# Optimization experiments

Hardware: AMD Instinct MI355X
Metric: run time of the kernel (lower is better)

Reference implementation:

```python
"""Hybrid bidirectional encoder trunk: DEPTH layers, each laid out as
  macaron half-step SwiGLU FFN -> parallel-branch token mixing (MLA + bidirectional GLA,
  merged by per-channel sigmoid gates, one output projection) -> macaron half-step SwiGLU FFN.
Every sub-layer uses sandwich RMSNorm: pre-norm on its input and post-norm on its output,
and the post-norm output is what gets added to the residual.
The same parameter arrays process two request groups:
  x_prompt (BATCH, SEQ, D_MODEL)          -> y_prompt (BATCH, SEQ, D_MODEL)
  x_sample (DEC_BATCH, DEC_SEQ, D_MODEL)  -> y_sample (DEC_BATCH, DEC_SEQ, D_MODEL)
"""
import jax, jax.numpy as jnp
from jax import lax
import numpy as np

D_MODEL = 1024
BATCH = 1
SEQ = 16384
DEPTH = 4
DEC_BATCH = 2
DEC_SEQ = 16384

MLA_HEADS = 8
NOPE_DIM = 64
ROPE_DIM = 32
QK_DIM = NOPE_DIM + ROPE_DIM
MLA_V_DIM = 64
Q_LORA = 256
KV_LORA = 128
MLA_WIDTH = MLA_HEADS * MLA_V_DIM
ROPE_THETA = 10000.0
Q_BLOCK = 128
GLA_HEADS = 4
GLA_KEY = D_MODEL // 2
GLA_VAL = D_MODEL
GLA_DK = GLA_KEY // GLA_HEADS
GLA_DV = GLA_VAL // GLA_HEADS
GATE_RANK = 16
GATE_NORM = 16.0
CHUNK = 64
D_FF = 2816
EPS = 1e-6
P_IN = Q_LORA + KV_LORA + ROPE_DIM + 2 * GLA_KEY + GLA_VAL + 2 * GATE_RANK + GLA_VAL + 2 * D_MODEL


def _rmsnorm(x, g):
    xf = x.astype(jnp.float32)
    y = xf * lax.rsqrt(jnp.mean(xf * xf, axis=-1, keepdims=True) + EPS)
    return (y * g.astype(jnp.float32)).astype(x.dtype)


def _swiglu(u, w_in, w_out):
    a, b = jnp.split(u @ w_in, 2, axis=-1)
    return (jax.nn.silu(a) * b) @ w_out


def _rope_tables(s):
    inv_freq = 1.0 / (ROPE_THETA ** (jnp.arange(0, ROPE_DIM, 2, dtype=jnp.float32) / ROPE_DIM))
    ang = jnp.arange(s, dtype=jnp.float32)[:, None] * inv_freq[None, :]
    return jnp.cos(ang)[:, None, :], jnp.sin(ang)[:, None, :]


def _rope(x, cos, sin):
    half = ROPE_DIM // 2
    c, s = cos.astype(x.dtype), sin.astype(x.dtype)
    x1, x2 = x[..., :half], x[..., half:]
    return jnp.concatenate([x1 * c - x2 * s, x2 * c + x1 * s], axis=-1)


def _mla(cq, ckv, kpe, q_norm_g, w_uq, kv_norm_g, w_ukv):
    b, s, _ = cq.shape
    cos, sin = _rope_tables(s)
    q = (_rmsnorm(cq, q_norm_g) @ w_uq).reshape(b, s, MLA_HEADS, QK_DIM)
    q = jnp.concatenate([q[..., :NOPE_DIM], _rope(q[..., NOPE_DIM:], cos, sin)], axis=-1)
    kv = (_rmsnorm(ckv, kv_norm_g) @ w_ukv).reshape(b, s, MLA_HEADS, NOPE_DIM + MLA_V_DIM)
    k_nope, v = kv[..., :NOPE_DIM], kv[..., NOPE_DIM:]
    k_pe = _rope(kpe[:, :, None, :], cos, sin)
    k = jnp.concatenate([k_nope, jnp.broadcast_to(k_pe, (b, s, MLA_HEADS, ROPE_DIM))], axis=-1)
    scale = QK_DIM ** -0.5
    nq = s // Q_BLOCK
    qb = q.reshape(b, nq, Q_BLOCK, MLA_HEADS, QK_DIM).transpose(1, 0, 2, 3, 4)

    def attend(q_blk):
        sc = jnp.einsum('bqhd,bkhd->bhqk', q_blk, k).astype(jnp.float32) * scale
        p = jax.nn.softmax(sc, axis=-1).astype(v.dtype)
        return jnp.einsum('bhqk,bkhd->bqhd', p, v)

    o = lax.map(attend, qb)
    return o.transpose(1, 0, 2, 3, 4).reshape(b, s, MLA_WIDTH)


def _gla_chunked(q, k, v, g):
    b, s, h, dk = q.shape
    dv = v.shape[-1]
    n = s // CHUNK
    to_c = lambda t: t.reshape(b, n, CHUNK, h, t.shape[-1]).transpose(0, 3, 1, 2, 4)
    q, k, v, g = to_c(q), to_c(k), to_c(v), to_c(g)
    cb = jnp.cumsum(g, axis=3)
    cb_last = cb[:, :, :, -1:, :]
    q_t = q * jnp.exp(cb)
    k_t = k * jnp.exp(-cb)
    k_s = k * jnp.exp(cb_last - cb)
    mask = jnp.tril(jnp.ones((CHUNK, CHUNK), dtype=bool))
    att = jnp.where(mask, jnp.einsum('bhncd,bhned->bhnce', q_t, k_t), 0.0)
    o_intra = jnp.einsum('bhnce,bhnev->bhncv', att, v)
    u = jnp.einsum('bhncd,bhncv->bhndv', k_s, v)
    decay = jnp.exp(cb_last[:, :, :, 0, :])

    def step(state, inp):
        d, uc = inp
        return d[..., None] * state + uc, state

    init = jnp.zeros((b, h, dk, dv), jnp.float32)
    _, s_prev = lax.scan(step, init, (jnp.moveaxis(decay, 2, 0), jnp.moveaxis(u, 2, 0)))
    s_prev = jnp.moveaxis(s_prev, 0, 2)
    o = o_intra + jnp.einsum('bhncd,bhndv->bhncv', q_t, s_prev)
    return o.transpose(0, 2, 3, 1, 4).reshape(b, s, h, dv)


def _gla(gq, gk, gv, ga, gog, wa2_f, ba_f, wa2_b, ba_b, norm_g):
    b, s, _ = gq.shape
    f32 = jnp.float32
    q = gq.reshape(b, s, GLA_HEADS, GLA_DK).astype(f32) * (GLA_DK ** -0.5)
    k = gk.reshape(b, s, GLA_HEADS, GLA_DK).astype(f32)
    v = gv.reshape(b, s, GLA_HEADS, GLA_DV).astype(f32)
    ga_f, ga_b = ga[..., :GATE_RANK], ga[..., GATE_RANK:]
    g_f = (jax.nn.log_sigmoid((ga_f @ wa2_f + ba_f).astype(f32)) / GATE_NORM).reshape(b, s, GLA_HEADS, GLA_DK)
    g_b = (jax.nn.log_sigmoid((ga_b @ wa2_b + ba_b).astype(f32)) / GATE_NORM).reshape(b, s, GLA_HEADS, GLA_DK)
    fl = lambda t: jnp.flip(t, axis=1)
    o = _gla_chunked(q, k, v, g_f) + fl(_gla_chunked(fl(q), fl(k), fl(v), fl(g_b)))
    o = _rmsnorm(o, norm_g)
    o = o * jax.nn.silu(gog.reshape(b, s, GLA_HEADS, GLA_DV).astype(f32))
    return o.reshape(b, s, GLA_VAL).astype(gq.dtype)


def _split_in(z):
    sizes = (Q_LORA, KV_LORA, ROPE_DIM, GLA_KEY, GLA_KEY, GLA_VAL, 2 * GATE_RANK, GLA_VAL, 2 * D_MODEL)
    idx = np.cumsum(sizes)[:-1].tolist()
    return jnp.split(z, idx, axis=-1)


def _trunk(x, ffn1_pre_g, ffn1_w_in, ffn1_w_out, ffn1_post_g, mix_pre_g, w_in,
           q_norm_g, w_uq, kv_norm_g, w_ukv, w_oa, gla_wa2_f, gla_ba_f, gla_wa2_b, gla_ba_b,
           gla_norm_g, w_ob, w_out, mix_post_g, ffn2_pre_g, ffn2_w_in, ffn2_w_out, ffn2_post_g):
    for l in range(DEPTH):
        x = x + 0.5 * _rmsnorm(_swiglu(_rmsnorm(x, ffn1_pre_g[l]), ffn1_w_in[l], ffn1_w_out[l]), ffn1_post_g[l])
        u = _rmsnorm(x, mix_pre_g[l])
        cq, ckv, kpe, gq, gk, gv, ga, gog, bg = _split_in(u @ w_in[l])
        o_a = _mla(cq, ckv, kpe, q_norm_g[l], w_uq[l], kv_norm_g[l], w_ukv[l]) @ w_oa[l]
        o_b = _gla(gq, gk, gv, ga, gog, gla_wa2_f[l], gla_ba_f[l], gla_wa2_b[l], gla_ba_b[l], gla_norm_g[l]) @ w_ob[l]
        gate = jax.nn.sigmoid(bg)
        merged = gate[..., :D_MODEL] * o_a + gate[..., D_MODEL:] * o_b
        x = x + _rmsnorm(merged @ w_out[l], mix_post_g[l])
        x = x + 0.5 * _rmsnorm(_swiglu(_rmsnorm(x, ffn2_pre_g[l]), ffn2_w_in[l], ffn2_w_out[l]), ffn2_post_g[l])
    return x


def setup_inputs(seed: int = 0) -> dict:
    key = jax.random.key(seed)
    ks = iter(jax.random.split(key, 32))
    nrm = lambda shape, fan_in: jax.random.normal(next(ks), shape, jnp.float32) * (fan_in ** -0.5)
    gain = lambda n: 1.0 + 0.05 * jax.random.normal(next(ks), (DEPTH, n), jnp.float32)
    bias = lambda n: 0.01 * jax.random.normal(next(ks), (DEPTH, n), jnp.float32)
    return {
        "x_prompt": jax.random.normal(next(ks), (BATCH, SEQ, D_MODEL), jnp.float32),
        "x_sample": jax.random.normal(next(ks), (DEC_BATCH, DEC_SEQ, D_MODEL), jnp.float32),
        "ffn1_pre_g": gain(D_MODEL),
        "ffn1_w_in": nrm((DEPTH, D_MODEL, 2 * D_FF), D_MODEL),
        "ffn1_w_out": nrm((DEPTH, D_FF, D_MODEL), D_FF),
        "ffn1_post_g": gain(D_MODEL),
        "mix_pre_g": gain(D_MODEL),
        "w_in": nrm((DEPTH, D_MODEL, P_IN), D_MODEL),
        "q_norm_g": gain(Q_LORA),
        "w_uq": nrm((DEPTH, Q_LORA, MLA_HEADS * QK_DIM), Q_LORA),
        "kv_norm_g": gain(KV_LORA),
        "w_ukv": nrm((DEPTH, KV_LORA, MLA_HEADS * (NOPE_DIM + MLA_V_DIM)), KV_LORA),
        "w_oa": nrm((DEPTH, MLA_WIDTH, D_MODEL), MLA_WIDTH),
        "gla_wa2_f": nrm((DEPTH, GATE_RANK, GLA_KEY), GATE_RANK),
        "gla_ba_f": bias(GLA_KEY),
        "gla_wa2_b": nrm((DEPTH, GATE_RANK, GLA_KEY), GATE_RANK),
        "gla_ba_b": bias(GLA_KEY),
        "gla_norm_g": gain(GLA_DV),
        "w_ob": nrm((DEPTH, GLA_VAL, D_MODEL), GLA_VAL),
        "w_out": nrm((DEPTH, D_MODEL, D_MODEL), D_MODEL),
        "mix_post_g": gain(D_MODEL),
        "ffn2_pre_g": gain(D_MODEL),
        "ffn2_w_in": nrm((DEPTH, D_MODEL, 2 * D_FF), D_MODEL),
        "ffn2_w_out": nrm((DEPTH, D_FF, D_MODEL), D_FF),
        "ffn2_post_g": gain(D_MODEL),
    }


def reference(x_prompt, x_sample, ffn1_pre_g, ffn1_w_in, ffn1_w_out, ffn1_post_g, mix_pre_g, w_in,
              q_norm_g, w_uq, kv_norm_g, w_ukv, w_oa, gla_wa2_f, gla_ba_f, gla_wa2_b, gla_ba_b,
              gla_norm_g, w_ob, w_out, mix_post_g, ffn2_pre_g, ffn2_w_in, ffn2_w_out, ffn2_post_g):
    y_prompt = _trunk(x_prompt, ffn1_pre_g, ffn1_w_in, ffn1_w_out, ffn1_post_g, mix_pre_g, w_in,
                      q_norm_g, w_uq, kv_norm_g, w_ukv, w_oa, gla_wa2_f, gla_ba_f, gla_wa2_b, gla_ba_b,
                      gla_norm_g, w_ob, w_out, mix_post_g, ffn2_pre_g, ffn2_w_in, ffn2_w_out, ffn2_post_g)
    y_sample = _trunk(x_sample, ffn1_pre_g, ffn1_w_in, ffn1_w_out, ffn1_post_g, mix_pre_g, w_in,
                      q_norm_g, w_uq, kv_norm_g, w_ukv, w_oa, gla_wa2_f, gla_ba_f, gla_wa2_b, gla_ba_b,
                      gla_norm_g, w_ob, w_out, mix_post_g, ffn2_pre_g, ffn2_w_in, ffn2_w_out, ffn2_post_g)
    return (y_prompt, y_sample)
```

## Files before the change

### kernel.hip

```cpp
#include <hip/hip_runtime.h>
#include <hip/hip_cooperative_groups.h>
#include <cstdio>
namespace cg = cooperative_groups;

typedef unsigned short u16;
typedef short bf16x8 __attribute__((ext_vector_type(8)));
typedef short s16x4 __attribute__((ext_vector_type(4)));
typedef float f32x16 __attribute__((ext_vector_type(16)));
typedef __bf16 bf2_t __attribute__((ext_vector_type(2)));
typedef float f2_t __attribute__((ext_vector_type(2)));
typedef unsigned u32x4 __attribute__((ext_vector_type(4)));
#define DI __device__ __forceinline__
#define MFMA(a, b, c) __builtin_amdgcn_mfma_f32_32x32x16_bf16((a), (b), (c), 0, 0, 0)

constexpr int SEQ = 16384;
constexpr int NSEQ = 3;
constexpr int MALL = SEQ * NSEQ;
constexpr int DM = 1024;
constexpr int DFF = 2816;
constexpr int NFF2 = 5632;
constexpr int PIN = 5568;
constexpr int ZLD = 5632;
constexpr int Z_CQ = 0, Z_CKV = 256, Z_KPE = 384, Z_GQ = 416, Z_GK = 928, Z_GV = 1440, Z_GA = 2464, Z_GOG = 2496, Z_BG = 3520;
constexpr float EPS = 1e-6f;
// ... 116 lines not shown
            asm volatile("s_waitcnt vmcnt(0)" ::: "memory");
            const unsigned og = xb_add(&bar[XB_TOP], 1u);
            const unsigned tg = og / nx;
            if (og + 1u == (tg + 1u) * nx) xb_add(&bar[XB_TOPGEN], 1u);
            else XB_SPIN(xb_ld(&bar[XB_TOPGEN]) == tg, bar);
            __builtin_amdgcn_fence(__ATOMIC_ACQUIRE, "agent");
            xb_add(&bar[XB_XGEN(bx_)], 1u);
            asm volatile("s_waitcnt vmcnt(0)" ::: "memory");
        } else {
            XB_SPIN(xb_ld(&bar[XB_XGEN(bx_)]) == gen, bar);
            __builtin_amdgcn_fence(__ATOMIC_ACQUIRE, "agent");
            asm volatile("s_waitcnt vmcnt(0)" ::: "memory");
        }
    }
    __syncthreads();
}

constexpr int LROW = 72;
constexpr int GEMM_LDS = 2 * 128 * LROW * 2;

struct Acc { f32x16 a[4][2]; };

DI void acc_zero(Acc& c) {
#pragma unroll
  for (int i = 0; i < 4; ++i)
#pragma unroll
    for (int j = 0; j < 2; ++j)
#pragma unroll
      for (int k = 0; k < 16; ++k) c.a[i][j][k] = 0.f;
}

DI void gll16(const u16* g, char* l) {
  __builtin_amdgcn_global_load_lds((const __attribute__((address_space(1))) unsigned*)g,
                                   (__attribute__((address_space(3))) unsigned*)l, 16, 0, 0);
}
DI void gemm_kloop(const u16* __restrict__ A, int lda, const u16* __restrict__ B, int ldb, int K, u16* smem, Acc& c) {
  const int t = opaque_tid();
  const int lane = t & 63, w = t >> 6, r = lane & 31, h = lane >> 5;
  const int wm = w >> 1, wn = w & 1;
  char* lds = (char*)smem;
  const int nk = K >> 5;
  const int row0 = t >> 2, c0 = t & 3;
  const int sw0 = (c0 ^ ((row0 >> 2) & 3)) * 8;
  const u16* ga0 = A + (size_t)row0 * lda + sw0;
  const u16* gb0 = B + (size_t)row0 * ldb + sw0;
  const size_t a64 = (size_t)64 * lda, b64 = (size_t)64 * ldb;
  const int loff = t * 16;
#define GEMM_ISSUE(kt_, st_)                                         \
  do {                                                               \
    const int kk_ = ((kt_) < nk ? (kt_) : (nk - 1)) * 32;            \
    char* sp_ = lds + (st_) * 24576 + loff;                          \
    gll16(ga0 + kk_, sp_);                                           \
    gll16(ga0 + a64 + kk_, sp_ + 4096);                              \
    gll16(ga0 + 2 * a64 + kk_, sp_ + 8192);                          \
    gll16(ga0 + 3 * a64 + kk_, sp_ + 12288);                         \
    gll16(gb0 + kk_, sp_ + 16384);                                   \
    gll16(gb0 + b64 + kk_, sp_ + 20480);                             \
  } while (0)
  __syncthreads();
  GEMM_ISSUE(0, 0);
  GEMM_ISSUE(1, 1);
  const int fsw = (r >> 2) & 3;
  const int aoff = (wm * 128 + r) * 64, boff = 16384 + (wn * 64 + r) * 64;
  int scur = 0, snext = 2;
  for (int kt = 0; kt < nk; ++kt) {
    asm volatile("s_waitcnt vmcnt(6)" ::: "memory");
    __builtin_amdgcn_s_barrier();
    asm volatile("" ::: "memory");
    GEMM_ISSUE(kt + 2, snext);
    __builtin_amdgcn_sched_barrier(0);
    const char* st = lds + scur * 24576;
#pragma unroll
    for (int ks = 0; ks < 2; ++ks) {
      const int q = ((ks * 2 + h) ^ fsw) * 16;
      bf16x8 fa[4], fb[2];
#pragma unroll
      for (int i = 0; i < 4; ++i) fa[i] = *(const bf16x8*)(st + aoff + i * 2048 + q);
#pragma unroll
      for (int i = 0; i < 2; ++i) fb[i] = *(const bf16x8*)(st + boff + i * 2048 + q);
#pragma unroll
      for (int i = 0; i < 4; ++i)
#pragma unroll
        for (int j = 0; j < 2; ++j) c.a[i][j] = MFMA(fa[i], fb[j], c.a[i][j]);
    }
    __builtin_amdgcn_sched_barrier(0);
    snext = scur;
    scur = (scur == 2) ? 0 : scur + 1;
  }
  asm volatile("s_waitcnt vmcnt(0)" ::: "memory");
  __builtin_amdgcn_s_barrier();
  asm volatile("" ::: "memory");
#undef GEMM_ISSUE
}

DI void row_scales(const u16* __restrict__ base, int ld, int K, float* sc, int NR) {
  const int t = opaque_tid();
  const int row = (NR == 256) ? t : (t >> 1);
  const int part = (NR == 256) ? 0 : (t & 1);
  const int len = (NR == 256) ? K : (K / 2);
  const u16* p = base + (size_t)row * ld + part * len;
  float ss = 0.f;
  for (int i = 0; i < len / 8; ++i) {
    u32x4 v = *(const u32x4*)(p + i * 8);
#pragma unroll
    for (int j = 0; j < 4; ++j) { float a = bflo(v[j]), b = bfhi(v[j]); ss += a * a + b * b; }
  }
  if (NR != 256) ss += __shfl_xor(ss, 1);
  if (part == 0) sc[row] = rsqrtf(ss / (float)K + EPS);
}


template <int NI, class V, class R>
DI void epi_store(u16* smem, V val, R rowfn) {
  const int t = opaque_tid();
  const int lane = t & 63, w = t >> 6, r = lane & 31, h = lane >> 5;
  char* reg = (char*)smem + w * 18432;
#pragma unroll
  for (int mi = 0; mi < 4; ++mi)
#pragma unroll
    for (int ni = 0; ni < NI; ++ni)
#pragma unroll
      for (int i = 0; i < 16; ++i)
        *(u16*)(reg + (mi * 32 + crow(i, h)) * 144 + (ni * 32 + r) * 2) = f2bf(val(mi, ni, i));
  __builtin_amdgcn_sched_barrier(0);
  constexpr int CPR = NI * 4;
  constexpr int RPI = 64 / CPR;
  const int rr = lane / CPR, ch = lane % CPR;
#pragma unroll
  for (int k = 0; k < 128 / RPI; ++k) {
    const int row = k * RPI + rr;
    u32x4 v = *(const u32x4*)(reg + row * 144 + ch * 16);
    rowfn(row, ch * 8, v);
  }
}

DI void tile_coords(int id, int MT, int NT, int& tm, int& tn) {
  const int per = 32 * NT;
  const int sr = id / per, rem = id - sr * per;
  tn = rem >> 5;
  tm = sr * 32 + (rem & 31);
}

#define EPI_LOOP                                   \
  _Pragma("unroll") for (int mi = 0; mi < 4; ++mi) \
  _Pragma("unroll") for (int ni = 0; ni < 2; ++ni) \
  _Pragma("unroll") for (int i = (__builtin_amdgcn_sched_barrier(0), 0); i < 16; ++i)

constexpr int SMEM_BYTES = 74752;

__global__ void __launch_bounds__(256, 2) fwd_megakernel(Params p) {
  cg::grid_group grid = cg::this_grid();
  __shared__ __attribute__((aligned(16))) char smem_raw[SMEM_BYTES];
  u16* smem = (u16*)smem_raw;
  const int G = gridDim.x, bid = blockIdx.x;
  __shared__ uint4 xb_words;
  if (threadIdx.x == 0) xb_words = make_uint4(0u, 0u, 0u, 0u);
  __syncthreads();
  XcdBarrier xb = xcd_barrier_post((unsigned*)(p.ws + OFF_BAR), (volatile LAS unsigned*)&xb_words);

  char* ws = p.ws;
#define Wb ((u16*)(ws + OFF_WB))
#define ropec ((float*)(ws + OFF_ROPE))
#define ropes (((float*)(ws + OFF_ROPE)) + SEQ * 16)
#define Hb ((u16*)(ws + OFF_H))
#define Yb ((u16*)(ws + OFF_Y))
#define ACT ((u16*)(ws + OFF_ACT))
#define Z ((u16*)(ws + OFF_Z))
#define Qb ((u16*)(ws + OFF_Q))
#define KN ((u16*)(ws + OFF_KN))
#define VT ((u16*)(ws + OFF_VT))
#define KPE ((u16*)(ws + OFF_KPE))
#define OA ((u16*)(ws + OFF_OA))
#define ST ((u16*)(ws + OFF_ST))
#define DEC ((float*)(ws + OFF_DEC))
#define GC ((float*)(ws + OFF_GC))
#define OG ((u16*)(ws + OFF_OG))
#define MG ((u16*)(ws + OFF_MG))
  float* X = p.out;

  auto convert_weights = [&](int l) __attribute__((always_inline)) {
    const int t = opaque_tid();
    const int lane = t & 63, w = t >> 6, r = lane & 31, h = lane >> 5;
    const int wm = w >> 1, wn = w & 1;
    (void)lane; (void)r; (void)h; (void)wm; (void)wn;
    float* tile = (float*)smem_raw;
    for (int mat = 0; mat < 11; ++mat) {
      const float* src; int K, N; size_t dst; int map; const float* ksc = nullptr;
      switch (mat) {
        case 0: src = in_ptr(p, 3) + (size_t)l * DM * NFF2; K = DM; N = NFF2; dst = W_FFN1_IN; map = 1; break;
        case 1: src = in_ptr(p, 4) + (size_t)l * DFF * DM; K = DFF; N = DM; dst = W_FFN1_OUT; map = 0; break;
        case 2: src = in_ptr(p, 7) + (size_t)l * DM * PIN; K = DM; N = PIN; dst = W_IN; map = 0; break;
        case 3: src = in_ptr(p, 9) + (size_t)l * 256 * 768; K = 256; N = 768; dst = W_UQ; map = 0; ksc = in_ptr(p, 8) + l * 256; break;
        case 4: src = in_ptr(p, 11) + (size_t)l * 128 * 1024; K = 128; N = 1024; dst = W_KN; map = 2; ksc = in_ptr(p, 10) + l * 128; break;
        case 5: src = in_ptr(p, 12) + (size_t)l * 512 * DM; K = 512; N = DM; dst = W_OA; map = 0; break;
        case 6: src = in_ptr(p, 18) + (size_t)l * DM * DM; K = DM; N = DM; dst = W_OB; map = 0; break;
        case 7: src = in_ptr(p, 19) + (size_t)l * DM * DM; K = DM; N = DM; dst = W_OUT; map = 0; break;
        case 8: src = in_ptr(p, 22) + (size_t)l * DM * NFF2; K = DM; N = NFF2; dst = W_FFN2_IN; map = 1; break;
        case 9: src = in_ptr(p, 23) + (size_t)l * DFF * DM; K = DFF; N = DM; dst = W_FFN2_OUT; map = 0; break;
        default: src = nullptr; K = DM; N = 64; dst = W_IN + (size_t)PIN * DM; map = 3; break;
      }
      const int kt_n = K / 64, nt_n = N / 64;
      for (int id = bid; id < kt_n * nt_n; id += G) {
        const int kt = id % kt_n, nt = id / kt_n;
        const int k0 = kt * 64, n0 = nt * 64;
        __syncthreads();
        if (map != 3) {
#pragma unroll
          for (int i = 0; i < 4; ++i) {
            const int kk = (t >> 4) + 16 * i, nn = (t & 15) * 4;
            float4 v = *(const float4*)(src + (size_t)(k0 + kk) * N + n0 + nn);
            float sc = ksc ? ksc[k0 + kk] : 1.f;
            tile[kk * 65 + nn + 0] = v.x * sc; tile[kk * 65 + nn + 1] = v.y * sc;
            tile[kk * 65 + nn + 2] = v.z * sc; tile[kk * 65 + nn + 3] = v.w * sc;
          }
        }
        __syncthreads();
        const int nl = t >> 2, kc = (t & 3) * 16;
        const int n = n0 + nl;
        size_t drow;
        if (map == 0) drow = dst + (size_t)n * K;
        else if (map == 1) { const int isb = n >= DFF; const int j = n - isb * DFF; drow = dst + (size_t)((j >> 5) * 64 + isb * 32 + (j & 31)) * K; }
        else if (map == 2) { const int hd = n >> 7, cc = n & 127; drow = (cc < 64) ? (W_KN + (size_t)(hd * 64 + cc) * K) : (W_V + (size_t)(hd * 64 + cc - 64) * K); }
        else drow = dst + (size_t)nl * K;
        unsigned o[8];
#pragma unroll
        for (int j = 0; j < 8; ++j) {
          float a = (map == 3) ? 0.f : tile[(kc + 2 * j) * 65 + nl];
          float b = (map == 3) ? 0.f : tile[(kc + 2 * j + 1) * 65 + nl];
          o[j] = pk2(a, b);
        }
        uint4* dp = (uint4*)(Wb + drow + k0 + kc);
        dp[0] = make_uint4(o[0], o[1], o[2], o[3]);
        dp[1] = make_uint4(o[4], o[5], o[6], o[7]);
      }
    }
  };

  auto rn_pass = [&](int mode, float coef, const float* post_g, const float* pre_g) __attribute__((always_inline)) {
    const int t = opaque_tid();
    const int lane = t & 63, w = t >> 6, r = lane & 31, h = lane >> 5;
    const int wm = w >> 1, wn = w & 1;
    (void)lane; (void)r; (void)h; (void)wm; (void)wn;
    typedef float f4v __attribute__((ext_vector_type(4)));
    typedef unsigned u2v __attribute__((ext_vector_type(2)));
    const int gw = bid * 4 + w, nw = G * 4;
    constexpr int RB = 4;
    f4v pg[4], qg[4];
#pragma unroll
    for (int i = 0; i < 4; ++i) {
      pg[i] = (mode == 1) ? *(const f4v*)(post_g + lane * 4 + 256 * i) : (f4v){0.f, 0.f, 0.f, 0.f};
      qg[i] = pre_g ? *(const f4v*)(pre_g + lane * 4 + 256 * i) : (f4v){0.f, 0.f, 0.f, 0.f};
    }
    for (int row0 = gw; row0 < MALL; row0 += RB * nw) {
      f4v xv[RB][4];
      u2v yu[RB][4];
#pragma unroll
      for (int j = 0; j < RB; ++j) {
        int row = row0 + j * nw;
        if (row >= MALL) row = row0;
        const float* xs;
        if (mode == 0) xs = (row < SEQ) ? (in_ptr(p, 0) + (size_t)row * DM) : (in_ptr(p, 1) + (size_t)(row - SEQ) * DM);
        else xs = X + (size_t)row * DM;
#pragma unroll
        for (int i = 0; i < 4; ++i) xv[j][i] = *(const f4v*)(xs + lane * 4 + 256 * i);
        if (mode == 1) {
#pragma unroll
          for (int i = 0; i < 4; ++i) yu[j][i] = *(const u2v*)(Yb + (size_t)row * DM + lane * 4 + 256 * i);
        }
      }
#pragma unroll
      for (int j = 0; j < RB; ++j) {
        const int row = row0 + j * nw;
        if (row < MALL) {
          if (mode == 1) {
            float yv[16];
            float ss = 0.f;
#pragma unroll
            for (int i = 0; i < 4; ++i) {
              yv[4 * i + 0] = bflo(yu[j][i][0]); yv[4 * i + 1] = bfhi(yu[j][i][0]);
              yv[4 * i + 2] = bflo(yu[j][i][1]); yv[4 * i + 3] = bfhi(yu[j][i][1]);
            }
#pragma unroll
            for (int i = 0; i < 16; ++i) ss += yv[i] * yv[i];
            ss = wave_sum(ss);
            const float ry = rsqrtf(ss * (1.f / DM) + EPS) * coef;
#pragma unroll
            for (int i = 0; i < 4; ++i)
#pragma unroll
              for (int k = 0; k < 4; ++k) xv[j][i][k] += yv[4 * i + k] * ry * pg[i][k];
          }
#pragma unroll
          for (int i = 0; i < 4; ++i) *(f4v*)(X + (size_t)row * DM + lane * 4 + 256 * i) = xv[j][i];
          if (pre_g) {
            float ss = 0.f;
#pragma unroll
            for (int i = 0; i < 4; ++i)
#pragma unroll
              for (int k = 0; k < 4; ++k) ss += xv[j][i][k] * xv[j][i][k];
            ss = wave_sum(ss);
            const float rx = rsqrtf(ss * (1.f / DM) + EPS);
#pragma unroll
            for (int i = 0; i < 4; ++i) {
              u2v o;
              o[0] = pk2(xv[j][i][0] * rx * qg[i][0], xv[j][i][1] * rx * qg[i][1]);
              o[1] = pk2(xv[j][i][2] * rx * qg[i][2], xv[j][i][3] * rx * qg[i][3]);
              *(u2v*)(Hb + (size_t)row * DM + lane * 4 + 256 * i) = o;
            }
          }
        }
      }
    }
  };

  auto ffn_in = [&](size_t woff) __attribute__((always_inline)) {
    const int t = opaque_tid();
    const int lane = t & 63, w = t >> 6, r = lane & 31, h = lane >> 5;
    const int wm = w >> 1, wn = w & 1;
    (void)lane; (void)r; (void)h; (void)wm; (void)wn;
    const int MT = MALL / 256, NT = NFF2 / 128;
    for (int id = bid; id < MT * NT; id += G) {
      int tm, tn; tile_coords(id, MT, NT, tm, tn);
      const int m0 = tm * 256, n0 = tn * 128;
      Acc c; acc_zero(c);
      gemm_kloop(Hb + (size_t)m0 * DM, DM, Wb + woff + (size_t)n0 * DM, DM, DM, smem, c);
#ifdef DUP_KLOOP
      acc_zero(c);
      gemm_kloop(Hb + (size_t)m0 * DM, DM, Wb + woff + (size_t)n0 * DM, DM, DM, smem, c);
#endif
      const int jb0 = ((n0 + wn * 64) >> 6) * 32;
      const unsigned obase = (unsigned)((m0 + wm * 128) * DFF + jb0);
      epi_store<1>(smem,
        [&](int mi, int ni, int i) { return siluf_(c.a[mi][0][i]) * c.a[mi][1][i]; },
        [&](int row, int col, u32x4 v) { *(u32x4*)(ACT + obase + (unsigned)(row * DFF + col)) = v; });
    }
  };
  auto gemm_plain = [&](const u16* A, int lda, int K, const u16* Bt, u16* C, int ldc, int M, int N) __attribute__((always_inline)) {
    const int t = opaque_tid();
    const int lane = t & 63, w = t >> 6, r = lane & 31, h = lane >> 5;
    const int wm = w >> 1, wn = w & 1;
    (void)lane; (void)r; (void)h; (void)wm; (void)wn;
    const int MT = M / 256, NT = N / 128;
    for (int id = bid; id < MT * NT; id += G) {
      int tm, tn; tile_coords(id, MT, NT, tm, tn);
      const int m0 = tm * 256, n0 = tn * 128;
      Acc c; acc_zero(c);
      gemm_kloop(A + (size_t)m0 * lda, lda, Bt + (size_t)n0 * K, K, K, smem, c);
      const unsigned obase = (unsigned)((m0 + wm * 128) * ldc + n0 + wn * 64);
      epi_store<2>(smem,
        [&](int mi, int ni, int i) { return c.a[mi][ni][i]; },
        [&](int row, int col, u32x4 v) { *(u32x4*)(C + obase + (unsigned)(row * ldc + col)) = v; });
    }
  };

  auto prep_phase = [&](int l) __attribute__((always_inline)) {
    const int t = opaque_tid();
    const int lane = t & 63, w = t >> 6, r = lane & 31, h = lane >> 5;
    const int wm = w >> 1, wn = w & 1;
    (void)lane; (void)r; (void)h; (void)wm; (void)wn;
    float* sc = (float*)(smem_raw + 2 * GEMM_LDS);
    const int NQ = 64 * 6, NK = 64 * 4, NV = 2 * 128, NPE = 64, NG1 = NCHUNK * 4;
    const float qscale = 0.10206207261596577f * 1.4426950408889634f;
    {
      for (int id = bid; id < NG1; id += G) {
        const int t = opaque_tid();
        const int lane = t & 63, w = t >> 6, r = lane & 31, h = lane >> 5;
        const int wm = w >> 1, wn = w & 1;
        (void)lane; (void)r; (void)h; (void)wm; (void)wn;
        const int n = id >> 2, hd = id & 3;
        const int t0 = n * 64;
        u16* ksT = smem;
        u16* vT = smem + 2 * 128 * LROW;
        u16* sk = vT;
        float* sga = (float*)(smem_raw + 55296);
        __syncthreads();
        {
          const int cc = t >> 2, part = t & 3;
          const u16* kp = Z + (size_t)(t0 + cc) * ZLD + Z_GK + hd * 128 + part * 32;
#pragma unroll
          for (int j = 0; j < 4; ++j) *(u32x4*)(sk + cc * 128 + part * 32 + j * 8) = *(const u32x4*)(kp + j * 8);
          u32x4 gv = *(const u32x4*)(Z + (size_t)(t0 + cc) * ZLD + Z_GA + part * 8);
#pragma unroll
          for (int k = 0; k < 4; ++k) { sga[cc * 32 + part * 8 + 2 * k] = bflo(gv[k]); sga[cc * 32 + part * 8 + 2 * k + 1] = bfhi(gv[k]); }
        }
        __syncthreads();
        {
          const int dir = t >> 7, d = t & 127;
          const float* wa2 = (dir ? in_ptr(p, 15) : in_ptr(p, 13)) + (size_t)l * 16 * 512 + hd * 128 + d;
          const float ba = ((dir ? in_ptr(p, 16) : in_ptr(p, 14)) + (size_t)l * 512)[hd * 128 + d];
          float wcol[16];
#pragma unroll
          for (int rr = 0; rr < 16; ++rr) wcol[rr] = wa2[rr * 512];
          const float* gar = sga + dir * 16;
          float tot = 0.f;
          for (int cc = 0; cc < 64; ++cc) {
            float pre = ba;
#pragma unroll
            for (int rr = 0; rr < 16; ++rr) pre += gar[cc * 32 + rr] * wcol[rr];
            tot += (fminf(pre, 0.f) - __logf(1.f + __expf(-fabsf(pre)))) * (1.f / 16.f);
          }
          DEC[((size_t)(n * 4 + hd) * 2 + dir) * 128 + d] = __expf(tot);
          float* gc = GC + (size_t)dir * SEQ * 512 + (size_t)t0 * 512 + hd * 128 + d;
          float cb = 0.f;
          u16* krow_out = ksT + (dir * 128 + d) * LROW;
          for (int ci = 0; ci < 64; ++ci) {
            const int cc = dir ? (63 - ci) : ci;
            float pre = ba;
#pragma unroll
            for (int rr = 0; rr < 16; ++rr) pre += gar[cc * 32 + rr] * wcol[rr];
            cb += (fminf(pre, 0.f) - __logf(1.f + __expf(-fabsf(pre)))) * (1.f / 16.f);
            gc[cc * 512] = cb;
            krow_out[cc] = f2bf(bf2f(sk[cc * 128 + d]) * __expf(tot - cb));
          }
        }
        for (int half = 0; half < 2; ++half) {
          __syncthreads();
          {
            const int cc = t & 63, part = t >> 6;
#pragma unroll
            for (int q = 0; q < 4; ++q) {
              const int cg8 = (part * 4 + q) * 8;
              uint4 v = *(const uint4*)(Z + (size_t)(t0 + cc) * ZLD + Z_GV + hd * 256 + half * 128 + cg8);
              unsigned u[4] = {v.x, v.y, v.z, v.w};
#pragma unroll
              for (int j = 0; j < 4; ++j) {
                vT[(cg8 + 2 * j) * LROW + cc] = (u16)(u[j] & 0xffffu);
                vT[(cg8 + 2 * j + 1) * LROW + cc] = (u16)(u[j] >> 16);
              }
            }
          }
          __syncthreads();
#pragma unroll
          for (int dir = 0; dir < 2; ++dir) {
            f32x16 acc[4];
#pragma unroll
            for (int j = 0; j < 4; ++j)
#pragma unroll
              for (int k = 0; k < 16; ++k) acc[j][k] = 0.f;
#pragma unroll
            for (int ks = 0; ks < 4; ++ks) {
              bf16x8 fa = *(const bf16x8*)(vT + (w * 32 + r) * LROW + ks * 16 + h * 8);
#pragma unroll
              for (int nt = 0; nt < 4; ++nt) {
                bf16x8 fb = *(const bf16x8*)(ksT + (dir * 128 + nt * 32 + r) * LROW + ks * 16 + h * 8);
                acc[nt] = MFMA(fb, fa, acc[nt]);
              }
            }
            u16* stp = ST + ((size_t)(n * 4 + hd) * 2 + dir) * 32768;
#pragma unroll
            for (int nt = 0; nt < 4; ++nt)
#pragma unroll
              for (int g4 = 0; g4 < 4; ++g4) {
                uint2 o;
                o.x = pk2(acc[nt][4 * g4 + 0], acc[nt][4 * g4 + 1]);
                o.y = pk2(acc[nt][4 * g4 + 2], acc[nt][4 * g4 + 3]);
                *(uint2*)(stp + (unsigned)((half * 128 + w * 32 + r) * 128 + nt * 32 + 8 * g4 + 4 * h)) = o;
              }
          }
        }
      }
      for (int q = bid; q < NQ; q += G) {
        const int t = opaque_tid();
        const int lane = t & 63, w = t >> 6, r = lane & 31, h = lane >> 5;
        const int wm = w >> 1, wn = w & 1;
        (void)lane; (void)r; (void)h; (void)wm; (void)wn;
        const int tm = q / 6, tn = q % 6;
        const int m0 = tm * 256, n0 = tn * 128;
        __syncthreads();
        row_scales(Z + (size_t)m0 * ZLD + Z_CQ, ZLD, 256, sc, 256);
        Acc c; acc_zero(c);
        gemm_kloop(Z + (size_t)m0 * ZLD + Z_CQ, ZLD, Wb + W_UQ + (size_t)n0 * 256, 256, 256, smem, c);
        {
          const unsigned obase = (unsigned)((m0 + wm * 128) * 768 + n0 + wn * 64);
          epi_store<2>(smem,
            [&](int mi, int ni, int i) {
              const int cb0 = n0 + wn * 64 + ni * 32;
              const bool rope = ((cb0 >> 5) % 3) == 2;
              const int rl = wm * 128 + mi * 32 + crow(i, h);
              float v = c.a[mi][ni][i] * sc[rl];
              const float pv = __shfl_xor(v, 16);
              if (rope) {
                const int row = m0 + rl;
                const float cs = ropec[row * 16 + (r & 15)], sn = ropes[row * 16 + (r & 15)];
                v = (r < 16) ? (v * cs - pv * sn) : (v * cs + pv * sn);
              }
              return v * qscale;
            },
            [&](int row, int col, u32x4 v) { *(u32x4*)(Qb + obase + (unsigned)(row * 768 + col)) = v; });
        }
      }
      for (int q = (bid + G - (NQ % G)) % G; q < NK; q += G) {
        const int t = opaque_tid();
        const int lane = t & 63, w = t >> 6, r = lane & 31, h = lane >> 5;
        const int wm = w >> 1, wn = w & 1;
        (void)lane; (void)r; (void)h; (void)wm; (void)wn;
        const int tm = q >> 2, tn = q & 3;
        const int m0 = tm * 256, n0 = tn * 128;
        __syncthreads();
        row_scales(Z + (size_t)m0 * ZLD + Z_CKV, ZLD, 128, sc, 256);
        Acc c; acc_zero(c);
        gemm_kloop(Z + (size_t)m0 * ZLD + Z_CKV, ZLD, Wb + W_KN + (size_t)n0 * 128, 128, 128, smem, c);
        {
          const unsigned obase = (unsigned)((m0 + wm * 128) * 512 + n0 + wn * 64);
          epi_store<2>(smem,
            [&](int mi, int ni, int i) { return c.a[mi][ni][i] * sc[wm * 128 + mi * 32 + crow(i, h)]; },
            [&](int row, int col, u32x4 v) { *(u32x4*)(KN + obase + (unsigned)(row * 512 + col)) = v; });
        }
      }
      for (int q = (bid + G - ((NQ + NK) % G)) % G; q < NV; q += G) {
        const int t = opaque_tid();
        const int lane = t & 63, w = t >> 6, r = lane & 31, h = lane >> 5;
        const int wm = w >> 1, wn = w & 1;
        (void)lane; (void)r; (void)h; (void)wm; (void)wn;
        const int tm = q & 1, tn = q >> 1;
        const int m0 = tm * 256, n0 = tn * 128;
        __syncthreads();
        row_scales(Z + (size_t)n0 * ZLD + Z_CKV, ZLD, 128, sc, 128);
        Acc c; acc_zero(c);
        gemm_kloop(Wb + W_V + (size_t)m0 * 128, 128, Z + (size_t)n0 * ZLD + Z_CKV, ZLD, 128, smem, c);
        {
          const unsigned obase = (unsigned)((m0 + wm * 128) * SEQ + n0 + wn * 64);
          epi_store<2>(smem,
            [&](int mi, int ni, int i) { return c.a[mi][ni][i] * sc[wn * 64 + ni * 32 + r]; },
            [&](int row, int col, u32x4 v) { *(u32x4*)(VT + obase + (unsigned)(row * SEQ + col)) = v; });
        }
      }
      for (int q = (bid + G - ((NQ + NK + NV) % G)) % G; q < NPE; q += G) {
        const int t = opaque_tid();
        const int lane = t & 63, w = t >> 6, r = lane & 31, h = lane >> 5;
        const int wm = w >> 1, wn = w & 1;
        (void)lane; (void)r; (void)h; (void)wm; (void)wn;
        const int tok = q * 256 + t;
        const u16* src = Z + (size_t)tok * ZLD + Z_KPE;
        float v[32];
#pragma unroll
        for (int j = 0; j < 4; ++j) {
          uint4 u = *(const uint4*)(src + j * 8);
          unsigned uu[4] = {u.x, u.y, u.z, u.w};
#pragma unroll
          for (int k = 0; k < 4; ++k) { v[j * 8 + 2 * k] = bflo(uu[k]); v[j * 8 + 2 * k + 1] = bfhi(uu[k]); }
        }
        float o[32];
#pragma unroll
        for (int i = 0; i < 16; ++i) {
          const float cs = ropec[tok * 16 + i], sn = ropes[tok * 16 + i];
          o[i] = v[i] * cs - v[i + 16] * sn;
          o[i + 16] = v[i + 16] * cs + v[i] * sn;
        }
#pragma unroll
        for (int j = 0; j < 4; ++j) {
          uint4 u;
          u.x = pk2(o[j * 8 + 0], o[j * 8 + 1]); u.y = pk2(o[j * 8 + 2], o[j * 8 + 3]);
          u.z = pk2(o[j * 8 + 4], o[j * 8 + 5]); u.w = pk2(o[j * 8 + 6], o[j * 8 + 7]);
          *(uint4*)(KPE + (size_t)tok * 32 + j * 8) = u;
        }
      }
    }
  };

  auto attn_phase = [&](bool do_scan) __attribute__((always_inline)) {
    const int t = opaque_tid();
    const int lane = t & 63, w = t >> 6, r = lane & 31, h = lane >> 5;
    const int wm = w >> 1, wn = w & 1;
    (void)lane; (void)r; (void)h; (void)wm; (void)wn;
    if (do_scan) for (int id = bid; id < 512; id += G) {
      const int e = id * 256 + t;
      const int d2 = e & 63, v = (e >> 6) & 255, dir = (e >> 14) & 1, hd = e >> 15;
      float s0 = 0.f, s1 = 0.f;
      const size_t eoff = (size_t)v * 128 + 2 * d2;
      for (int i0 = 0; i0 < NCHUNK; i0 += 16) {
        unsigned uu[16];
        float2 dd[16];
#pragma unroll
        for (int j = 0; j < 16; ++j) {
          const int n = dir ? (NCHUNK - 1 - (i0 + j)) : (i0 + j);
          const size_t base = ((size_t)(n * 4 + hd) * 2 + dir);
          uu[j] = *(const unsigned*)(ST + base * 32768 + eoff);
          dd[j] = *(const float2*)(DEC + base * 128 + 2 * d2);
        }
#pragma unroll
        for (int j = 0; j < 16; ++j) {
          const int n = dir ? (NCHUNK - 1 - (i0 + j)) : (i0 + j);
          const size_t base = ((size_t)(n * 4 + hd) * 2 + dir);
          *(unsigned*)(ST + base * 32768 + eoff) = pk2(s0, s1);
          s0 = dd[j].x * s0 + bflo(uu[j]);
          s1 = dd[j].y * s1 + bfhi(uu[j]);
        }
      }
    }
    constexpr int KROW = 104;
    constexpr int VR = 68;
    constexpr int ABUF = 64 * KROW + 64 * VR;
    u16* sK = smem;
    u16* sV = smem + 64 * KROW;
    for (int id = bid; id < 8 * 64; id += G) {
      const int hd = id & 7, qb = id >> 3;
      const int q0 = qb * 256 + w * 64;
      bf16x8 bq[2][6];
#pragma unroll
      for (int qt = 0; qt < 2; ++qt)
#pragma unroll
        for (int ks = 0; ks < 6; ++ks) bq[qt][ks] = *(const bf16x8*)(Qb + (size_t)(q0 + qt * 32 + r) * 768 + hd * 96 + ks * 16 + h * 8);
      f32x16 O[2][2];
#pragma unroll
      for (int j = 0; j < 2; ++j)
#pragma unroll
        for (int qt = 0; qt < 2; ++qt)
#pragma unroll
          for (int k = 0; k < 16; ++k) O[j][qt][k] = 0.f;
      float m[2] = {0.f, 0.f}, lsum[2] = {0.f, 0.f};
      const int kr = t >> 2, kc = t & 3;
      const u16* knp = KN + (size_t)kr * 512 + hd * 64 + kc * 16;
      const u16* kpp = KPE + (size_t)kr * 32 + kc * 8;
      const u16* vpp = VT + (size_t)(hd * 64 + kr) * SEQ + kc * 16;
      u32x4 rk[3], rv[2];
      rk[0] = *(const u32x4*)(knp);
      rk[1] = *(const u32x4*)(knp + 8);
      rk[2] = *(const u32x4*)(kpp);
      rv[0] = *(const u32x4*)(vpp);
      rv[1] = *(const u32x4*)(vpp + 8);
      __syncthreads();
      *(u32x4*)(sK + kr * KROW + kc * 16) = rk[0];
      *(u32x4*)(sK + kr * KROW + kc * 16 + 8) = rk[1];
      *(u32x4*)(sK + kr * KROW + 64 + kc * 8) = rk[2];
      *(uint2*)(sV + kr * VR + kc * 16) = make_uint2(rv[0][0], rv[0][1]);
      *(uint2*)(sV + kr * VR + kc * 16 + 4) = make_uint2(rv[0][2], rv[0][3]);
      *(uint2*)(sV + kr * VR + kc * 16 + 8) = make_uint2(rv[1][0], rv[1][1]);
      *(uint2*)(sV + kr * VR + kc * 16 + 12) = make_uint2(rv[1][2], rv[1][3]);
      rk[0] = *(const u32x4*)(knp + (size_t)64 * 512);
      rk[1] = *(const u32x4*)(knp + (size_t)64 * 512 + 8);
      rk[2] = *(const u32x4*)(kpp + (size_t)64 * 32);
      rv[0] = *(const u32x4*)(vpp + 64);
      rv[1] = *(const u32x4*)(vpp + 64 + 8);
      __syncthreads();
      int cur = 0;
      for (int key0 = 0; key0 < SEQ; key0 += 64) {
        const u16* cK = sK + cur * ABUF;
        const u16* cV = sV + cur * ABUF;
        {
          u16* nK = sK + (cur ^ 1) * ABUF;
          u16* nV = sV + (cur ^ 1) * ABUF;
          *(u32x4*)(nK + kr * KROW + kc * 16) = rk[0];
          *(u32x4*)(nK + kr * KROW + kc * 16 + 8) = rk[1];
          *(u32x4*)(nK + kr * KROW + 64 + kc * 8) = rk[2];
          *(uint2*)(nV + kr * VR + kc * 16) = make_uint2(rv[0][0], rv[0][1]);
          *(uint2*)(nV + kr * VR + kc * 16 + 4) = make_uint2(rv[0][2], rv[0][3]);
          *(uint2*)(nV + kr * VR + kc * 16 + 8) = make_uint2(rv[1][0], rv[1][1]);
          *(uint2*)(nV + kr * VR + kc * 16 + 12) = make_uint2(rv[1][2], rv[1][3]);
          const int kn = (key0 + 128 < SEQ) ? (key0 + 128) : key0;
          rk[0] = *(const u32x4*)(knp + (size_t)kn * 512);
          rk[1] = *(const u32x4*)(knp + (size_t)kn * 512 + 8);
          rk[2] = *(const u32x4*)(kpp + (size_t)kn * 32);
          rv[0] = *(const u32x4*)(vpp + kn);
          rv[1] = *(const u32x4*)(vpp + kn + 8);
        }
        __builtin_amdgcn_sched_barrier(0);
        f32x16 S[2][2];
#pragma unroll
        for (int kt = 0; kt < 2; ++kt)
#pragma unroll
          for (int qt = 0; qt < 2; ++qt)
#pragma unroll
            for (int k = 0; k < 16; ++k) S[kt][qt][k] = -m[qt];
#pragma unroll
        for (int ks = 0; ks < 6; ++ks)
#pragma unroll
          for (int kt = 0; kt < 2; ++kt) {
            bf16x8 fa = *(const bf16x8*)(cK + (kt * 32 + r) * KROW + ks * 16 + h * 8);
            S[kt][0] = MFMA(fa, bq[0][ks], S[kt][0]);
            S[kt][1] = MFMA(fa, bq[1][ks], S[kt][1]);
          }
        bf16x8 pf[2][4];
#pragma unroll
        for (int qt = 0; qt < 2; ++qt) {
          float mloc = S[0][qt][0];
#pragma unroll
          for (int kt = 0; kt < 2; ++kt)
#pragma unroll
            for (int k = 0; k < 16; ++k) mloc = fmaxf(mloc, S[kt][qt][k]);
          mloc = fmaxf(mloc, __shfl_xor(mloc, 32));
          if (__builtin_amdgcn_ballot_w64(mloc > 0.f) != 0ull) {
            const float delta = fmaxf(mloc, 0.f);
            const float alpha = __builtin_amdgcn_exp2f(-delta);
            m[qt] += delta;
            lsum[qt] *= alpha;
#pragma unroll
            for (int j = 0; j < 2; ++j)
#pragma unroll
              for (int k = 0; k < 16; ++k) O[j][qt][k] *= alpha;
#pragma unroll
            for (int kt = 0; kt < 2; ++kt)
#pragma unroll
              for (int k = 0; k < 16; ++k) S[kt][qt][k] -= delta;
          }
          float ps = 0.f;
#pragma unroll
          for (int kt = 0; kt < 2; ++kt)
#pragma unroll
            for (int k = 0; k < 16; ++k) { S[kt][qt][k] = __builtin_amdgcn_exp2f(S[kt][qt][k]); ps += S[kt][qt][k]; }
          lsum[qt] += ps;
#pragma unroll
          for (int s2 = 0; s2 < 4; ++s2) {
            const int kt = s2 >> 1, sx = s2 & 1;
            unsigned pw[4];
#pragma unroll
            for (int j = 0; j < 4; ++j) pw[j] = pk2(S[kt][qt][8 * sx + 2 * j], S[kt][qt][8 * sx + 2 * j + 1]);
            pf[qt][s2] = __builtin_bit_cast(bf16x8, make_uint4(pw[0], pw[1], pw[2], pw[3]));
          }
        }
#pragma unroll
        for (int s2 = 0; s2 < 4; ++s2) {
          const int kt = s2 >> 1, sx = s2 & 1;
#pragma unroll
          for (int dt = 0; dt < 2; ++dt) {
            const u16* vp = cV + (dt * 32 + r) * VR + kt * 32 + 16 * sx + 4 * h;
            uint2 lo = *(const uint2*)(vp);
            uint2 hi = *(const uint2*)(vp + 8);
            bf16x8 fv = __builtin_bit_cast(bf16x8, make_uint4(lo.x, lo.y, hi.x, hi.y));
            O[dt][0] = MFMA(fv, pf[0][s2], O[dt][0]);
            O[dt][1] = MFMA(fv, pf[1][s2], O[dt][1]);
          }
        }
        cur ^= 1;
        __syncthreads();
      }
#pragma unroll
      for (int qt = 0; qt < 2; ++qt) {
        const float lt = lsum[qt] + __shfl_xor(lsum[qt], 32);
        const float inv = 1.f / lt;
#pragma unroll
        for (int dt = 0; dt < 2; ++dt)
#pragma unroll
          for (int g4 = 0; g4 < 4; ++g4) {
            uint2 o;
            o.x = pk2(O[dt][qt][4 * g4 + 0] * inv, O[dt][qt][4 * g4 + 1] * inv);
            o.y = pk2(O[dt][qt][4 * g4 + 2] * inv, O[dt][qt][4 * g4 + 3] * inv);
            *(uint2*)(OA + (size_t)(q0 + qt * 32 + r) * 512 + hd * 64 + dt * 32 + 8 * g4 + 4 * h) = o;
          }
      }
    }
  };

  auto gla_out_phase = [&](int l) __attribute__((always_inline)) {
    const int t = opaque_tid();
    const int lane = t & 63, w = t >> 6, r = lane & 31, h = lane >> 5;
    const int wm = w >> 1, wn = w & 1;
    (void)lane; (void)r; (void)h; (void)wm; (void)wn;
    constexpr int QROW = 136;
// ... 65 lines not shown
        f32x16 at[2];
#pragma unroll
        for (int et = 0; et < 2; ++et) {
#pragma unroll
          for (int k = 0; k < 16; ++k) at[et][k] = 0.f;
#pragma unroll
          for (int ks = 0; ks < 8; ++ks) {
            bf16x8 fa = *(const bf16x8*)(sKt + (et * 32 + r) * QROW + ks * 16 + h * 8);
            bf16x8 fbq = *(const bf16x8*)(bqp + ks * 16);
            at[et] = MFMA(fa, fbq, at[et]);
          }
          const int cidx = cs * 32 + r;
#pragma unroll
          for (int k = 0; k < 16; ++k) {
            const int e = et * 32 + crow(k, h);
            const bool keep = dir ? (e >= cidx) : (e <= cidx);
            at[et][k] = keep ? at[et][k] : 0.f;
          }
        }
#pragma unroll
        for (int s2 = 0; s2 < 4; ++s2) {
          const int et = s2 >> 1, s = s2 & 1;
          unsigned pw[4];
#pragma unroll
          for (int j = 0; j < 4; ++j) pw[j] = pk2(at[et][8 * s + 2 * j], at[et][8 * s + 2 * j + 1]);
          bf16x8 pf = __builtin_bit_cast(bf16x8, make_uint4(pw[0], pw[1], pw[2], pw[3]));
#pragma unroll
          for (int mt = 0; mt < 4; ++mt) {
            const u16* vp = sVT + (vh * 128 + mt * 32 + r) * LROW + et * 32 + 16 * s + 4 * h;
            uint2 lo = *(const uint2*)(vp);
            uint2 hi = *(const uint2*)(vp + 8);
            bf16x8 fv = __builtin_bit_cast(bf16x8, make_uint4(lo.x, lo.y, hi.x, hi.y));
            acc[mt] = MFMA(fv, pf, acc[mt]);
          }
        }
#pragma unroll
        for (int bb = 0; bb < 8; ++bb) {
          const int mt = bb >> 1, kb = bb & 1;
          if (bb + 1 < 8) {
            const int mt1 = (bb + 1) >> 1, kb1 = (bb + 1) & 1;
#pragma unroll
            for (int ks = 0; ks < 4; ++ks) fs[(bb + 1) & 1][ks] = *(const bf16x8*)(stp + (size_t)(vh * 128 + mt1 * 32 + r) * 128 + (kb1 * 4 + ks) * 16 + h * 8);
          }
          __builtin_amdgcn_sched_barrier(0);
#pragma unroll
          for (int ks = 0; ks < 4; ++ks) { bf16x8 fbq = *(const bf16x8*)(bqp + (kb * 4 + ks) * 16); acc[mt] = MFMA(fs[bb & 1][ks], fbq, acc[mt]); }
          __builtin_amdgcn_sched_barrier(0);
        }
      }
      float ss = 0.f;
#pragma unroll
      for (int mt = 0; mt < 4; ++mt)
#pragma unroll
        for (int k = 0; k < 16; ++k) ss += acc[mt][k] * acc[mt][k];
      ss += __shfl_xor(ss, 32);
      if (h == 0) sred[vh * 64 + cs * 32 + r] = ss;
      __syncthreads();
      const float rs = rsqrtf((sred[cs * 32 + r] + sred[64 + cs * 32 + r]) * (1.f / 256.f) + EPS);
#pragma unroll
      for (int mt = 0; mt < 4; ++mt)
#pragma unroll
        for (int g4 = 0; g4 < 4; ++g4) {
          uint2 o;
          o.x = pk2(acc[mt][4 * g4 + 0] * rs, acc[mt][4 * g4 + 1] * rs);
          o.y = pk2(acc[mt][4 * g4 + 2] * rs, acc[mt][4 * g4 + 3] * rs);
          *(uint2*)(sO + (cs * 32 + r) * OROW + vh * 128 + mt * 32 + 8 * g4 + 4 * h) = o;
        }
      __syncthreads();
      {
        const int t3 = opaque_tid();
        const int cc = t3 >> 2, vp0 = (t3 & 3) * 64;
        const float* ng = in_ptr(p, 17) + (size_t)l * 256;
#pragma unroll
        for (int j = 0; j < 8; ++j) {
          const int v0 = vp0 + j * 8;
          uint4 ov = *(const uint4*)(sO + cc * OROW + v0);
          uint4 gv = *(const uint4*)(Z + (size_t)(t0 + cc) * ZLD + Z_GOG + hd * 256 + v0);
          float4 n0 = *(const float4*)(ng + v0), n1 = *(const float4*)(ng + v0 + 4);
          const float nn[8] = {n0.x, n0.y, n0.z, n0.w, n1.x, n1.y, n1.z, n1.w};
          const unsigned ou[4] = {ov.x, ov.y, ov.z, ov.w};
          const unsigned gu[4] = {gv.x, gv.y, gv.z, gv.w};
          unsigned res[4];
#pragma unroll
          for (int k = 0; k < 4; ++k)
            res[k] = pk2(bflo(ou[k]) * nn[2 * k] * siluf_(bflo(gu[k])), bfhi(ou[k]) * nn[2 * k + 1] * siluf_(bfhi(gu[k])));
          *(uint4*)(OG + (size_t)(t0 + cc) * DM + hd * 256 + v0) = make_uint4(res[0], res[1], res[2], res[3]);
        }
      }
    }
  };

  auto merge_phase = [&]() __attribute__((always_inline)) {
    const int t = opaque_tid();
    const int lane = t & 63, w = t >> 6, r = lane & 31, h = lane >> 5;
    const int wm = w >> 1, wn = w & 1;
    (void)lane; (void)r; (void)h; (void)wm; (void)wn;
    const int MT = SEQ / 256, NT = DM / 128;
    for (int id = bid; id < MT * NT; id += G) {
      int tm, tn; tile_coords(id, MT, NT, tm, tn);
      const int m0 = tm * 256, n0 = tn * 128;
      Acc c; acc_zero(c);
      gemm_kloop(OA + (size_t)m0 * 512, 512, Wb + W_OA + (size_t)n0 * 512, 512, 512, smem, c);
      {
        const unsigned zbase = (unsigned)((m0 + wm * 128) * ZLD + Z_BG + n0 + wn * 64);
        const unsigned obase = (unsigned)((m0 + wm * 128) * DM + n0 + wn * 64);
        epi_store<2>(smem,
          [&](int mi, int ni, int i) { return c.a[mi][ni][i]; },
          [&](int row, int col, u32x4 v) {
            const u32x4 g = *(const u32x4*)(Z + zbase + (unsigned)(row * ZLD + col));
            u32x4 o;
#pragma unroll
            for (int k = 0; k < 4; ++k) o[k] = pk2(bflo(v[k]) * sigmoidf_(bflo(g[k])), bfhi(v[k]) * sigmoidf_(bfhi(g[k])));
            *(u32x4*)(MG + obase + (unsigned)(row * DM + col)) = o;
          });
      }
      acc_zero(c);
      gemm_kloop(OG + (size_t)m0 * DM, DM, Wb + W_OB + (size_t)n0 * DM, DM, DM, smem, c);
      {
        const int t2 = opaque_tid();
        const int wm2 = t2 >> 7, wn2 = (t2 >> 6) & 1;
        const unsigned zbase = (unsigned)((m0 + wm2 * 128) * ZLD + Z_BG + DM + n0 + wn2 * 64);
        const unsigned obase = (unsigned)((m0 + wm2 * 128) * DM + n0 + wn2 * 64);
        epi_store<2>(smem,
          [&](int mi, int ni, int i) { return c.a[mi][ni][i]; },
          [&](int row, int col, u32x4 v) {
            const u32x4 g = *(const u32x4*)(Z + zbase + (unsigned)(row * ZLD + col));
            const u32x4 pm = *(const u32x4*)(MG + obase + (unsigned)(row * DM + col));
            u32x4 o;
#pragma unroll
            for (int k = 0; k < 4; ++k)
              o[k] = pk2(bflo(pm[k]) + bflo(v[k]) * sigmoidf_(bflo(g[k])), bfhi(pm[k]) + bfhi(v[k]) * sigmoidf_(bfhi(g[k])));
            *(u32x4*)(MG + obase + (unsigned)(row * DM + col)) = o;
          });
      }
    }
  };

  for (int i = bid * 256 + opaque_tid(); i < SEQ * 16; i += G * 256) {
    const int pos = i >> 4, j = i & 15;
    const float inv_freq = exp2f(-(float)j * 0.8304820237218406f);
    const float angf = (float)pos * inv_freq;
    double a = (double)angf;
    const double twopi = 6.283185307179586476925286766559;
    a -= twopi * rint(a / twopi);
    const float af = (float)a;
    ropec[i] = __cosf(af);
    ropes[i] = __sinf(af);
  }
  convert_weights(0);
  rn_pass(0, 0.f, nullptr, in_ptr(p, 2));
  grid.sync();

  for (int l = 0; l < 4; ++l) {
    ffn_in(W_FFN1_IN);
#ifdef DUP_FFNIN
    xcd_barrier(xb);
    ffn_in(W_FFN1_IN);
#endif
    xcd_barrier(xb);
    gemm_plain(ACT, DFF, DFF, Wb + W_FFN1_OUT, Yb, DM, MALL, DM);
    xcd_barrier(xb);
    rn_pass(1, 0.5f, in_ptr(p, 5) + l * DM, in_ptr(p, 6) + l * DM);
    xcd_barrier(xb);
    for (int s = 0; s < NSEQ; ++s) {
      gemm_plain(Hb + (size_t)s * SEQ * DM, DM, DM, Wb + W_IN, Z, ZLD, SEQ, ZLD);
      xcd_barrier(xb);
      prep_phase(l);
#ifdef DUP_PREP
      xcd_barrier(xb);
      prep_phase(l);
#endif
      xcd_barrier(xb);
      attn_phase(true);
#ifdef DUP_ATTN
      xcd_barrier(xb);
      attn_phase(false);
#endif
      xcd_barrier(xb);
      gla_out_phase(l);
#ifdef DUP_GLAOUT
      xcd_barrier(xb);
      gla_out_phase(l);
#endif
      xcd_barrier(xb);
      merge_phase();
      xcd_barrier(xb);
      gemm_plain(MG, DM, DM, Wb + W_OUT, Yb + (size_t)s * SEQ * DM, DM, SEQ, DM);
      xcd_barrier(xb);
    }
    rn_pass(1, 1.0f, in_ptr(p, 20) + l * DM, in_ptr(p, 21) + l * DM);
    xcd_barrier(xb);
    ffn_in(W_FFN2_IN);
    xcd_barrier(xb);
    gemm_plain(ACT, DFF, DFF, Wb + W_FFN2_OUT, Yb, DM, MALL, DM);
    xcd_barrier(xb);
    rn_pass(1, 0.5f, in_ptr(p, 24) + l * DM, (l < 3) ? (in_ptr(p, 2) + (l + 1) * DM) : nullptr);
    if (l < 3) convert_weights(l + 1);
    xcd_barrier(xb);
  }
}

extern "C" void kernel_launch(void* const* d_in, const int* in_sizes, int n_in, void* d_out,
                              int out_size, void* d_ws, size_t ws_size, hipStream_t stream) {
  static int grid_blocks = 0;
  if (!grid_blocks) {
    int dev = 0, cus = 0, per_cu = 0;
    (void)hipGetDevice(&dev);
    (void)hipDeviceGetAttribute(&cus, hipDeviceAttributeMultiprocessorCount, dev);
    (void)hipOccupancyMaxActiveBlocksPerMultiprocessor(&per_cu, fwd_megakernel, 256, 0);
    if (per_cu > 2) per_cu = 2;
    if (per_cu < 1) per_cu = 1;
    grid_blocks = cus * per_cu;
  }
  Params p{};
  for (int i = 0; i < 25; ++i) p.in[i] = (const float*)d_in[i];
  p.out = (float*)d_out;
  p.ws = (char*)d_ws;
  (void)hipMemsetAsync((char*)d_ws + OFF_BAR, 0, XCD_BAR_WORDS * 4, stream);
  void* args[] = {&p};
  hipError_t e = hipLaunchCooperativeKernel((void*)fwd_megakernel, dim3(grid_blocks), dim3(256), args, 0, stream);
  if (e != hipSuccess) fprintf(stderr, "cooperative launch failed: %s (grid %d)\n", hipGetErrorString(e), grid_blocks);
}
```

Baseline: 28.99 ms.

## Overlap MLA attention with GLA output phase using parity-ordered blocks

Splits the attention phase into a GLA state-scan part and an MLA attention part, with a grid barrier right after the scan. The MLA attention and the GLA output phase then run between the same pair of barriers, and odd and even blocks execute them in opposite order, so the two independent workloads overlap and fill each other's tail imbalance. Empty asm statements make the block index opaque to the compiler, which is meant to stop it specialising or hoisting across the duplicated code paths. The cost is larger code from instantiating both orders, and possible register pressure or instruction-cache effects.

```diff
diff --git a/kernel.hip b/kernel.hip
--- a/kernel.hip
+++ b/kernel.hip
@@ -292,7 +292,8 @@
   cg::grid_group grid = cg::this_grid();
   __shared__ __attribute__((aligned(16))) char smem_raw[SMEM_BYTES];
   u16* smem = (u16*)smem_raw;
-  const int G = gridDim.x, bid = blockIdx.x;
+  const int G = gridDim.x;
+  int bid = blockIdx.x;
   __shared__ uint4 xb_words;
   if (threadIdx.x == 0) xb_words = make_uint4(0u, 0u, 0u, 0u);
   __syncthreads();
@@ -493,6 +494,7 @@
   };
 
   auto prep_phase = [&](int l) __attribute__((always_inline)) {
+    int pb_ = bid; asm volatile("" : "+s"(pb_));
     const int t = opaque_tid();
     const int lane = t & 63, w = t >> 6, r = lane & 31, h = lane >> 5;
     const int wm = w >> 1, wn = w & 1;
@@ -501,7 +503,7 @@
     const int NQ = 64 * 6, NK = 64 * 4, NV = 2 * 128, NPE = 64, NG1 = NCHUNK * 4;
     const float qscale = 0.10206207261596577f * 1.4426950408889634f;
     {
-      for (int id = bid; id < NG1; id += G) {
+      for (int id = pb_; id < NG1; id += G) {
         const int t = opaque_tid();
         const int lane = t & 63, w = t >> 6, r = lane & 31, h = lane >> 5;
         const int wm = w >> 1, wn = w & 1;
@@ -598,7 +600,7 @@
           }
         }
       }
-      for (int q = bid; q < NQ; q += G) {
+      for (int q = pb_; q < NQ; q += G) {
         const int t = opaque_tid();
         const int lane = t & 63, w = t >> 6, r = lane & 31, h = lane >> 5;
         const int wm = w >> 1, wn = w & 1;
@@ -628,7 +630,7 @@
             [&](int row, int col, u32x4 v) { *(u32x4*)(Qb + obase + (unsigned)(row * 768 + col)) = v; });
         }
       }
-      for (int q = (bid + G - (NQ % G)) % G; q < NK; q += G) {
+      for (int q = (pb_ + G - (NQ % G)) % G; q < NK; q += G) {
         const int t = opaque_tid();
         const int lane = t & 63, w = t >> 6, r = lane & 31, h = lane >> 5;
         const int wm = w >> 1, wn = w & 1;
@@ -646,7 +648,7 @@
             [&](int row, int col, u32x4 v) { *(u32x4*)(KN + obase + (unsigned)(row * 512 + col)) = v; });
         }
       }
-      for (int q = (bid + G - ((NQ + NK) % G)) % G; q < NV; q += G) {
+      for (int q = (pb_ + G - ((NQ + NK) % G)) % G; q < NV; q += G) {
         const int t = opaque_tid();
         const int lane = t & 63, w = t >> 6, r = lane & 31, h = lane >> 5;
         const int wm = w >> 1, wn = w & 1;
@@ -664,7 +666,7 @@
             [&](int row, int col, u32x4 v) { *(u32x4*)(VT + obase + (unsigned)(row * SEQ + col)) = v; });
         }
       }
-      for (int q = (bid + G - ((NQ + NK + NV) % G)) % G; q < NPE; q += G) {
+      for (int q = (pb_ + G - ((NQ + NK + NV) % G)) % G; q < NPE; q += G) {
         const int t = opaque_tid();
         const int lane = t & 63, w = t >> 6, r = lane & 31, h = lane >> 5;
         const int wm = w >> 1, wn = w & 1;
@@ -697,12 +699,12 @@
     }
   };
 
-  auto attn_phase = [&](bool do_scan) __attribute__((always_inline)) {
+  auto attn_phase = [&](int mode) __attribute__((always_inline)) {
     const int t = opaque_tid();
     const int lane = t & 63, w = t >> 6, r = lane & 31, h = lane >> 5;
     const int wm = w >> 1, wn = w & 1;
     (void)lane; (void)r; (void)h; (void)wm; (void)wn;
-    if (do_scan) for (int id = bid; id < 512; id += G) {
+    if (mode & 1) for (int id = bid; id < 512; id += G) {
       const int e = id * 256 + t;
       const int d2 = e & 63, v = (e >> 6) & 255, dir = (e >> 14) & 1, hd = e >> 15;
       float s0 = 0.f, s1 = 0.f;
@@ -732,7 +734,7 @@
     constexpr int ABUF = 64 * KROW + 64 * VR;
     u16* sK = smem;
     u16* sV = smem + 64 * KROW;
-    for (int id = bid; id < 8 * 64; id += G) {
+    if (mode & 2) for (int id = bid; id < 8 * 64; id += G) {
       const int hd = id & 7, qb = id >> 3;
       const int q0 = qb * 256 + w * 64;
       bf16x8 bq[2][6];
@@ -1104,6 +1106,7 @@
   grid.sync();
 
   for (int l = 0; l < 4; ++l) {
+    asm volatile("" : "+s"(bid));
     ffn_in(W_FFN1_IN);
 #ifdef DUP_FFNIN
     xcd_barrier(xb);
@@ -1115,6 +1118,7 @@
     rn_pass(1, 0.5f, in_ptr(p, 5) + l * DM, in_ptr(p, 6) + l * DM);
     xcd_barrier(xb);
     for (int s = 0; s < NSEQ; ++s) {
+      asm volatile("" : "+s"(bid));
       gemm_plain(Hb + (size_t)s * SEQ * DM, DM, DM, Wb + W_IN, Z, ZLD, SEQ, ZLD);
       xcd_barrier(xb);
       prep_phase(l);
@@ -1123,17 +1127,11 @@
       prep_phase(l);
 #endif
       xcd_barrier(xb);
-      attn_phase(true);
-#ifdef DUP_ATTN
+      attn_phase(1);
       xcd_barrier(xb);
-      attn_phase(false);
-#endif
-      xcd_barrier(xb);
-      gla_out_phase(l);
-#ifdef DUP_GLAOUT
-      xcd_barrier(xb);
-      gla_out_phase(l);
-#endif
+      int bpar_ = bid; asm volatile("" : "+s"(bpar_));
+      if (bpar_ & 1) { attn_phase(2); gla_out_phase(l); }
+      else { gla_out_phase(l); attn_phase(2); }
       xcd_barrier(xb);
       merge_phase();
       xcd_barrier(xb);
```

New measurement: 28.98 ms. Within noise of the previous version (-0.0%).
